# Kernel tuning notes

Hardware: AMD Instinct MI355X
Metric: run time of the kernel (lower is better)

The kernel has to match this reference:

```python
import math
import jax, jax.numpy as jnp
from jax import lax
import numpy as np

D_MODEL = 1024
BATCH = 4
SEQ = 8192
DEPTH = 2

CONV_WIDTH = D_MODEL // 4
CONV_KSIZE = 31
ML_HEADS = 4
ML_HEAD_DIM = D_MODEL // 16
ML_WIDTH = ML_HEADS * ML_HEAD_DIM
ML_QK_CONV = 4
ML_CHUNK = 128
DA_HEADS = 4
DA_QK_DIM = D_MODEL // 16
DA_V_DIM = 2 * DA_QK_DIM
DA_WIDTH = DA_HEADS * DA_V_DIM
Q_BLOCK = 128
D_FF = 4 * D_MODEL
SPLIT_SIZES = (CONV_WIDTH, CONV_WIDTH,
               2 * ML_WIDTH, ML_WIDTH, ML_WIDTH,
               ML_HEADS, ML_HEADS,
               DA_HEADS * 2 * DA_QK_DIM, DA_HEADS * 2 * DA_QK_DIM, DA_WIDTH)
SPLIT_POINTS = tuple(int(p) for p in np.cumsum(SPLIT_SIZES)[:-1])
D_IN_PROJ = sum(SPLIT_SIZES)
DEEPNORM_ALPHA = (2 * DEPTH) ** 0.25
DEEPNORM_BETA = (8 * DEPTH) ** -0.25
LN_EPS = 1e-5


def layer_norm(x, g, b=None):
    xf = x.astype(jnp.float32)
    mu = jnp.mean(xf, axis=-1, keepdims=True)
    var = jnp.mean(jnp.square(xf - mu), axis=-1, keepdims=True)
    y = ((xf - mu) * lax.rsqrt(var + LN_EPS)).astype(x.dtype) * g
    return y if b is None else y + b


def rms_norm(x, g):
    xf = x.astype(jnp.float32)
    y = xf * lax.rsqrt(jnp.mean(jnp.square(xf), axis=-1, keepdims=True) + LN_EPS)
    return y.astype(x.dtype) * g


def causal_depthwise_conv(x, w, b):
    ksize, ch = w.shape
    y = lax.conv_general_dilated(x, w[:, None, :].astype(x.dtype), window_strides=(1,),
                                 padding=((ksize - 1, 0),),
                                 dimension_numbers=('NWC', 'WIO', 'NWC'),
                                 feature_group_count=ch)
    return y + b


def mlstm_chunkwise(q, k, v, log_i, log_f):
    bsz, nh, s, dh = q.shape
    nc = s // ML_CHUNK
    f32 = jnp.float32
    q = q.astype(f32).reshape(bsz, nh, nc, ML_CHUNK, dh)
    k = (k.astype(f32) * dh ** -0.5).reshape(bsz, nh, nc, ML_CHUNK, dh)
    v = v.astype(f32).reshape(bsz, nh, nc, ML_CHUNK, dh)
    log_i = log_i.astype(f32).reshape(bsz, nh, nc, ML_CHUNK)
    log_f = log_f.astype(f32).reshape(bsz, nh, nc, ML_CHUNK)
    b = jnp.cumsum(log_f, axis=-1)
    g = b[..., -1]
    w_end = g[..., None] - b + log_i
    m_loc = jnp.max(w_end, axis=-1)
    p_end = jnp.exp(w_end - m_loc[..., None])
    c_loc = jnp.einsum('bhcsv,bhcsk->bhcvk', p_end[..., None] * v, k)
    n_loc = jnp.einsum('bhcs,bhcsk->bhck', p_end, k)

    def step(carry, xs):
        c, n, m = carry
        g_c, m_c, c_c, n_c = xs
        m_new = jnp.maximum(g_c + m, m_c)
        a = jnp.exp(g_c + m - m_new)
        e = jnp.exp(m_c - m_new)
        c_new = a[..., None, None] * c + e[..., None, None] * c_c
        n_new = a[..., None] * n + e[..., None] * n_c
        return (c_new, n_new, m_new), (c, n, m)

    init = (jnp.zeros((bsz, nh, dh, dh), f32), jnp.zeros((bsz, nh, dh), f32),
            jnp.zeros((bsz, nh), f32))
    xs = (jnp.moveaxis(g, 2, 0), jnp.moveaxis(m_loc, 2, 0),
          jnp.moveaxis(c_loc, 2, 0), jnp.moveaxis(n_loc, 2, 0))
    _, (c_prev, n_prev, m_prev) = lax.scan(step, init, xs)
    c_prev = jnp.moveaxis(c_prev, 0, 2)
    n_prev = jnp.moveaxis(n_prev, 0, 2)
    m_prev = jnp.moveaxis(m_prev, 0, 2)

    causal = jnp.tril(jnp.ones((ML_CHUNK, ML_CHUNK), dtype=bool))
    d = jnp.where(causal, b[..., :, None] - b[..., None, :] + log_i[..., None, :], -jnp.inf)
    inter = b + m_prev[..., None]
    m_pos = jnp.maximum(inter, jnp.max(d, axis=-1))
    a_inter = jnp.exp(inter - m_pos)
    sc = jnp.einsum('bhcjd,bhcsd->bhcjs', q, k) * jnp.exp(d - m_pos[..., None])
    num = (a_inter[..., None] * jnp.einsum('bhcvk,bhcjk->bhcjv', c_prev, q)
           + jnp.einsum('bhcjs,bhcsv->bhcjv', sc, v))
    den = a_inter * jnp.einsum('bhck,bhcjk->bhcj', n_prev, q) + jnp.sum(sc, axis=-1)
    h = num / jnp.maximum(jnp.abs(den), jnp.exp(-m_pos))[..., None]
    return h.reshape(bsz, nh, s, dh)


def diff_attention(q, k, v, lam, norm_g):
    bsz, s, nh, _, dk = q.shape
    dv = v.shape[-1]
    nqb = s // Q_BLOCK
    scale = dk ** -0.5
    kh = k.transpose(0, 2, 3, 1, 4)
    vh = v.transpose(0, 2, 1, 3)
    qb = q.transpose(0, 2, 3, 1, 4).reshape(bsz, nh, 2, nqb, Q_BLOCK, dk).transpose(3, 0, 1, 2, 4, 5)
    kpos = jnp.arange(s)

    def block(args):
        q_blk, i = args
        sc = jnp.einsum('bhmqd,bhmkd->bhmqk', q_blk, kh).astype(jnp.float32) * scale
        qpos = i * Q_BLOCK + jnp.arange(Q_BLOCK)
        sc = jnp.where(kpos[None, :] <= qpos[:, None], sc, -jnp.inf)
        p = jax.nn.softmax(sc, axis=-1)
        w = p[:, :, 0] - lam * p[:, :, 1]
        return jnp.einsum('bhqk,bhkv->bhqv', w.astype(vh.dtype), vh)

    o = lax.map(block, (qb, jnp.arange(nqb)))
    o = o.transpose(1, 0, 3, 2, 4).reshape(bsz, s, nh, dv)
    return rms_norm(o, norm_g)


def hybrid_mixer(x, w_in, b_igate, b_fgate, conv_dw_w, conv_dw_b, conv_ln_g, conv_ln_b,
                 conv_pw_w, conv_pw_b, ml_conv_w, ml_conv_b, ml_norm_g,
                 lam_q1, lam_k1, lam_q2, lam_k2, da_norm_g, w_out, lambda_init):
    bsz, s, _ = x.shape
    u = x @ w_in
    (c_a, c_g, m_qk, m_v, m_o, m_i, m_f, d_q, d_k, d_v) = jnp.split(u, SPLIT_POINTS, axis=-1)

    y = c_a * jax.nn.sigmoid(c_g)
    y = causal_depthwise_conv(y, conv_dw_w, conv_dw_b)
    y = jax.nn.silu(layer_norm(y, conv_ln_g, conv_ln_b))
    y_conv = y @ conv_pw_w + conv_pw_b

    qk = jax.nn.silu(causal_depthwise_conv(m_qk, ml_conv_w, ml_conv_b))
    q_m, k_m = jnp.split(qk, 2, axis=-1)
    to_heads = lambda t: t.reshape(bsz, s, ML_HEADS, ML_HEAD_DIM).transpose(0, 2, 1, 3)
    log_i = (m_i + b_igate).astype(jnp.float32).transpose(0, 2, 1)
    log_f = jax.nn.log_sigmoid((m_f + b_fgate).astype(jnp.float32)).transpose(0, 2, 1)
    h = mlstm_chunkwise(to_heads(q_m), to_heads(k_m), to_heads(m_v), log_i, log_f)
    h = h.transpose(0, 2, 1, 3).astype(x.dtype) * jax.nn.sigmoid(m_o).reshape(bsz, s, ML_HEADS, ML_HEAD_DIM)
    y_ml = layer_norm(h, ml_norm_g.reshape(ML_HEADS, ML_HEAD_DIM)).reshape(bsz, s, ML_WIDTH)

    lam = (jnp.exp(jnp.sum(lam_q1.astype(jnp.float32) * lam_k1.astype(jnp.float32)))
           - jnp.exp(jnp.sum(lam_q2.astype(jnp.float32) * lam_k2.astype(jnp.float32)))
           + lambda_init)
    y_da = diff_attention(d_q.reshape(bsz, s, DA_HEADS, 2, DA_QK_DIM),
                          d_k.reshape(bsz, s, DA_HEADS, 2, DA_QK_DIM),
                          d_v.reshape(bsz, s, DA_HEADS, DA_V_DIM), lam, da_norm_g)
    y_da = (y_da * (1.0 - lambda_init)).reshape(bsz, s, DA_WIDTH)

    return jnp.concatenate([y_conv, y_ml, y_da], axis=-1) @ w_out


def setup_inputs(seed: int = 0) -> dict:
    key = jax.random.key(seed)
    ks = jax.random.split(key, 26)
    L = DEPTH
    nrm = lambda k, shape, scale: jax.random.normal(k, shape, jnp.float32) * scale
    x = nrm(ks[0], (BATCH, SEQ, D_MODEL), 1.0)
    w_in = nrm(ks[1], (L, D_MODEL, D_IN_PROJ), D_MODEL ** -0.5)
    b_igate = nrm(ks[2], (L, ML_HEADS), 0.1)
    b_fgate = (jnp.broadcast_to(jnp.linspace(3.0, 6.0, ML_HEADS, dtype=jnp.float32), (L, ML_HEADS))
               + nrm(ks[3], (L, ML_HEADS), 0.01))
    conv_dw_w = nrm(ks[4], (L, CONV_KSIZE, CONV_WIDTH), CONV_KSIZE ** -0.5)
    conv_dw_b = nrm(ks[5], (L, CONV_WIDTH), 0.01)
    conv_ln_g = 1.0 + nrm(ks[6], (L, CONV_WIDTH), 0.01)
    conv_ln_b = nrm(ks[7], (L, CONV_WIDTH), 0.01)
    conv_pw_w = nrm(ks[8], (L, CONV_WIDTH, CONV_WIDTH), CONV_WIDTH ** -0.5 * DEEPNORM_BETA)
    conv_pw_b = nrm(ks[9], (L, CONV_WIDTH), 0.01)
    ml_conv_w = nrm(ks[10], (L, ML_QK_CONV, 2 * ML_WIDTH), ML_QK_CONV ** -0.5)
    ml_conv_b = nrm(ks[11], (L, 2 * ML_WIDTH), 0.01)
    ml_norm_g = 1.0 + nrm(ks[12], (L, ML_WIDTH), 0.01)
    lam_q1 = nrm(ks[13], (L, DA_QK_DIM), 0.1)
    lam_k1 = nrm(ks[14], (L, DA_QK_DIM), 0.1)
    lam_q2 = nrm(ks[15], (L, DA_QK_DIM), 0.1)
    lam_k2 = nrm(ks[16], (L, DA_QK_DIM), 0.1)
    da_norm_g = 1.0 + nrm(ks[17], (L, DA_V_DIM), 0.01)
    w_out = nrm(ks[18], (L, D_MODEL, D_MODEL), D_MODEL ** -0.5 * DEEPNORM_BETA)
    ln1_g = 1.0 + nrm(ks[19], (L, D_MODEL), 0.01)
    ln1_b = nrm(ks[20], (L, D_MODEL), 0.01)
    w_up = nrm(ks[21], (L, D_MODEL, D_FF), D_MODEL ** -0.5 * DEEPNORM_BETA)
    w_down = nrm(ks[22], (L, D_FF, D_MODEL), D_FF ** -0.5 * DEEPNORM_BETA)
    ln2_g = 1.0 + nrm(ks[23], (L, D_MODEL), 0.01)
    ln2_b = nrm(ks[24], (L, D_MODEL), 0.01)
    return {'x': x, 'w_in': w_in, 'b_igate': b_igate, 'b_fgate': b_fgate,
            'conv_dw_w': conv_dw_w, 'conv_dw_b': conv_dw_b, 'conv_ln_g': conv_ln_g,
            'conv_ln_b': conv_ln_b, 'conv_pw_w': conv_pw_w, 'conv_pw_b': conv_pw_b,
            'ml_conv_w': ml_conv_w, 'ml_conv_b': ml_conv_b, 'ml_norm_g': ml_norm_g,
            'lam_q1': lam_q1, 'lam_k1': lam_k1, 'lam_q2': lam_q2, 'lam_k2': lam_k2,
            'da_norm_g': da_norm_g, 'w_out': w_out, 'ln1_g': ln1_g, 'ln1_b': ln1_b,
            'w_up': w_up, 'w_down': w_down, 'ln2_g': ln2_g, 'ln2_b': ln2_b}


def reference(x, w_in, b_igate, b_fgate, conv_dw_w, conv_dw_b, conv_ln_g, conv_ln_b,
              conv_pw_w, conv_pw_b, ml_conv_w, ml_conv_b, ml_norm_g,
              lam_q1, lam_k1, lam_q2, lam_k2, da_norm_g, w_out, ln1_g, ln1_b,
              w_up, w_down, ln2_g, ln2_b):
    for l in range(DEPTH):
        lambda_init = 0.8 - 0.6 * math.exp(-0.3 * l)
        h = hybrid_mixer(x, w_in[l], b_igate[l], b_fgate[l], conv_dw_w[l], conv_dw_b[l],
                         conv_ln_g[l], conv_ln_b[l], conv_pw_w[l], conv_pw_b[l],
                         ml_conv_w[l], ml_conv_b[l], ml_norm_g[l],
                         lam_q1[l], lam_k1[l], lam_q2[l], lam_k2[l], da_norm_g[l],
                         w_out[l], lambda_init)
        x = layer_norm(DEEPNORM_ALPHA * x + h, ln1_g[l], ln1_b[l])
        h = jnp.square(jax.nn.relu(x @ w_up[l])) @ w_down[l]
        x = layer_norm(DEEPNORM_ALPHA * x + h, ln2_g[l], ln2_b[l])
    return x
```

## Files before the change

### kernel.hip

```cpp
#include <hip/hip_runtime.h>
#include <hip/hip_cooperative_groups.h>
#include <cstdio>
#include <cstdint>
#include <cmath>
namespace cg = cooperative_groups;
namespace pg8 {
#define PG8_LAS __attribute__((address_space(3)))
typedef unsigned short bf16_t;
typedef short bf16x8 __attribute__((ext_vector_type(8)));
typedef float f32x4 __attribute__((ext_vector_type(4)));
typedef unsigned u32x4 __attribute__((ext_vector_type(4)));
constexpr int BM = 256, BK = 64, HALF = 128, HTB = HALF * BK * 2  , STAGE_BYTES = 8 * HTB, NXCD = 8, WGM = 8;

__host__ __device__ __forceinline__ int lds_byte(int r, int c) { const int st = (r >> 4) * 2 + (c >> 5), rr = r & 15, cc = c & 31, ob = rr * 64 + cc * 2; return st * 1024 + (ob ^ (((ob >> 9) & 1) << 5)); }
__host__ __device__ __forceinline__ void stage_rc(int b, int& R, int& C) { const int st = b / 1024, sb = b % 1024, swz = sb ^ (((sb >> 9) & 1) << 5); R = (st >> 1) * 16 + swz / 64; C = (st & 1) * 32 + (swz % 64) / 2; }
__host__ __device__ __forceinline__ int perm32(int rho) { const int n = rho >> 4, i = rho & 15; return 8 * (i >> 2) + 4 * n + (i & 3); }

struct Unit { int pm, pn; };
struct Gemm { const bf16_t* A; const bf16_t* Bt; int M, N, K; };

struct StaticOrder {
    int nM, nN, nwg, G, c;
    __host__ __device__ void init(int M, int N, int G_, int c_) { nM = M / BM; nN = N / BM; nwg = nM * nN; G = G_; c = c_; }
    __host__ __device__ bool next(int i, Unit& u) const {
// ... 123 lines not shown
            PG8_WAIT_V(6); PG8_BAR; PG8_MMA(1, 1, At, B1); PG8_BAR;
            PG8_LDB(B0, 1, 0); PG8_SCHED; PG8_LDA(At, 1, 0); PG8_STAGE(PG8_SA(0, 1), a2 + hstep, voffA);
            PG8_WAIT_L(8); PG8_BAR; PG8_WAIT_L(0); PG8_MMA(0, 0, At, B0); PG8_BAR; PG8_SCHED;
            PG8_LDB(B1, 1, 1); PG8_STAGE(PG8_SB(1, 0), b3, voffB);
            PG8_BAR; PG8_WAIT_L(0); PG8_MMA(0, 1, At, B1); PG8_BAR;
            PG8_LDA(At, 1, 1); PG8_STAGE(PG8_SA(1, 0), a3, voffA);
            PG8_BAR; PG8_WAIT_L(0); PG8_MMA(1, 0, At, B0); PG8_BAR; PG8_SCHED;
            PG8_STAGE(PG8_SB(1, 1), b3 + hstep, voffB);
            PG8_WAIT_V(6); PG8_BAR; PG8_MMA(1, 1, At, B1); PG8_BAR;
            }
        }
        if constexpr (ALIGN_EPI) { if (wr == 0) PG8_BAR; }
        if constexpr (!Epi::AFTER_DRAIN) { E(acc, cur, wr, wc, fr, fq); S.done(cur); }
        if (!has_next) break;
#pragma unroll
        for (int a = 0; a < 2; ++a)
#pragma unroll
            for (int b = 0; b < 2; ++b)
#pragma unroll
                for (int m = 0; m < 4; ++m)
#pragma unroll
                    for (int n = 0; n < 2; ++n) acc[a][b][m][n] = (f32x4){0.f, 0.f, 0.f, 0.f};
        cur = nxt; cA = nA; cB = nB; ++ui;
        if constexpr (ALIGN_EPI) { if (wr == 1) PG8_BAR; }
    }
    PG8_WAIT_V(0);
    if constexpr (!ALIGN_EPI) { if (wr == 0) PG8_BAR; }
    PG8_BAR;
    if constexpr (Epi::AFTER_DRAIN) { E.fused(acc, cur, wr, wc, fr, fq, lds, wid, lane); S.done(cur); }
#undef PG8_SA
#undef PG8_SB
#undef PG8_STAGE
#undef PG8_LDA
#undef PG8_LDB
#undef PG8_MMA
#undef PG8_WAIT_V
#undef PG8_WAIT_L
#undef PG8_BAR
#undef PG8_SCHED
}
}

#define LAS __attribute__((address_space(3)))
typedef unsigned short bf16_t;
typedef short bf16x8 __attribute__((ext_vector_type(8)));
typedef short s16x4 __attribute__((ext_vector_type(4)));
typedef float f32x4 __attribute__((ext_vector_type(4)));
typedef float f32x16 __attribute__((ext_vector_type(16)));
typedef unsigned u32x4 __attribute__((ext_vector_type(4)));
typedef unsigned u32x2 __attribute__((ext_vector_type(2)));

constexpr int BATCH = 4, SEQ = 8192, DM = 1024, M = BATCH * SEQ, NU = 3072, DFF = 4096, NIN = 3080;
constexpr float LN_EPS = 1e-5f;
constexpr float ALPHA = 1.4142135623730951f;
constexpr int NTHREADS = 512, NWAVES = 8;
constexpr int LDS_BYTES = 147456;

constexpr size_t MiB = 1u << 20;
constexpr size_t WS_CTL = 0, CTL_BYTES = 65536;
constexpr size_t WS_WIN = 2 * MiB, WS_WOUT = 14 * MiB, WS_WUP = 18 * MiB, WS_WDN = 34 * MiB, WS_PW = 50 * MiB, WS_WG = 50 * MiB + 512 * 1024;
constexpr size_t WS_G = 51 * MiB, WS_XB = 52 * MiB, WS_CAT = 116 * MiB, WS_U = 180 * MiB, WS_END = 436 * MiB;
constexpr size_t WS_CL = 372 * MiB, WS_CP = 392 * MiB, WS_MS = 402 * MiB;

constexpr int UC_CA = 0, UC_CG = 256, UC_MQK = 512, UC_MV = 1024, UC_MO = 1280, UC_DQ = 1536, UC_DK = 2048, UC_DV = 2560;

struct Args { const float* in[25]; float* out; unsigned char* ws; };

__device__ __forceinline__ float wave_sum(float v) {
#pragma unroll
    for (int o = 1; o < 64; o <<= 1) v += __shfl_xor(v, o);
    return v;
}
__device__ __forceinline__ unsigned pk_bf16(float lo, float hi) { typedef float f2 __attribute__((ext_vector_type(2))); typedef __bf16 b2 __attribute__((ext_vector_type(2))); f2 v = {lo, hi}; b2 b = __builtin_convertvector(v, b2); return __builtin_bit_cast(unsigned, b); }
__device__ __forceinline__ float bf_lo(unsigned u) { return __uint_as_float(u << 16); }
__device__ __forceinline__ float bf_hi(unsigned u) { return __uint_as_float(u & 0xffff0000u); }
__device__ __forceinline__ float bf2f(bf16_t h) { return __uint_as_float(((unsigned)h) << 16); }
__device__ __forceinline__ bf16_t f2bf(float f) { return (bf16_t)(pk_bf16(f, 0.f) & 0xffffu); }
__device__ __forceinline__ float sigmoidf_(float x) { return 1.f / (1.f + __expf(-x)); }
#define LDS_WAIT() asm volatile("s_waitcnt lgkmcnt(0)" ::: "memory")
__device__ __forceinline__ f32x4 mfma16(bf16x8 a, bf16x8 b, f32x4 c) { return __builtin_amdgcn_mfma_f32_16x16x32_bf16(a, b, c, 0, 0, 0); }
__device__ __forceinline__ f32x16 mfma32(bf16x8 a, bf16x8 b, f32x16 c) { return __builtin_amdgcn_mfma_f32_32x32x16_bf16(a, b, c, 0, 0, 0); }
__device__ __forceinline__ int crow(int r, int hi) { return (r & 3) + 8 * (r >> 2) + 4 * hi; }

__device__ __forceinline__ void transpose_item(const float* W, int ldw, int k0, int nsrc0, bf16_t* WT, int ldt, int ndst0, LAS float* scr, int lane) {
#pragma unroll 8
    for (int i = 0; i < 32; ++i) { const int kk = 2 * i + (lane >> 5); scr[kk * 33 + (lane & 31)] = W[(size_t)(k0 + kk) * ldw + nsrc0 + (lane & 31)]; }
    LDS_WAIT();
    const int c = lane & 7;
#pragma unroll
    for (int j = 0; j < 4; ++j) { const int n = (lane >> 3) + 8 * j; const LAS float* s = scr + (8 * c) * 33 + n;
        u32x4 o; o.x = pk_bf16(s[0 * 33], s[1 * 33]); o.y = pk_bf16(s[2 * 33], s[3 * 33]); o.z = pk_bf16(s[4 * 33], s[5 * 33]); o.w = pk_bf16(s[6 * 33], s[7 * 33]);
        *(u32x4*)(WT + (size_t)(ndst0 + n) * ldt + k0 + 8 * c) = o; }
    LDS_WAIT();
}

template <bool DO_LN, bool DO_GATES>
__device__ __forceinline__ void row_pass(const float* src, float* dstf, bf16_t* dstb, const float* g, const float* bt, const float* Wg, float* G, int gw, int ngw, int lane) {
    for (int m = gw; m < M; m += ngw) {
        const f32x4* xr = (const f32x4*)(src + (size_t)m * DM) + lane;
        f32x4 v[4];
#pragma unroll
        for (int j = 0; j < 4; ++j) v[j] = xr[64 * j];
        if (DO_LN) {
            float s = 0.f;
#pragma unroll
            for (int j = 0; j < 4; ++j) s += (v[j].x + v[j].y) + (v[j].z + v[j].w);
            const float mean = wave_sum(s) * (1.f / DM); float s2 = 0.f;
#pragma unroll
            for (int j = 0; j < 4; ++j) { v[j] = v[j] - mean; s2 += (v[j].x * v[j].x + v[j].y * v[j].y) + (v[j].z * v[j].z + v[j].w * v[j].w); }
            const float rstd = 1.f / sqrtf(wave_sum(s2) * (1.f / DM) + LN_EPS);
            f32x4* of = (f32x4*)(dstf + (size_t)m * DM) + lane;
#pragma unroll
            for (int j = 0; j < 4; ++j) { const f32x4 gg = ((const f32x4*)g)[lane + 64 * j], bb = ((const f32x4*)bt)[lane + 64 * j]; v[j] = v[j] * rstd * gg + bb; of[64 * j] = v[j]; }
        }
        u32x2* ob = (u32x2*)(dstb + (size_t)m * DM) + lane;
#pragma unroll
        for (int j = 0; j < 4; ++j) { u32x2 w; w.x = pk_bf16(v[j].x, v[j].y); w.y = pk_bf16(v[j].z, v[j].w); ob[64 * j] = w; }
        if (DO_GATES) {
            float keep = 0.f;
#pragma unroll
            for (int jg = 0; jg < 8; ++jg) { float s = 0.f;
#pragma unroll
                for (int j = 0; j < 4; ++j) { const f32x4 w = ((const f32x4*)(Wg + jg * DM))[lane + 64 * j]; s += (v[j].x * w.x + v[j].y * w.y) + (v[j].z * w.z + v[j].w * w.w); }
                s = wave_sum(s); if (lane == jg) keep = s; }
            if (lane < 8) G[(size_t)m * 8 + lane] = keep;
        }
    }
}

constexpr int AT_KB = 64 * 272, AT_VB = 64 * 256, AT_V0 = 2 * AT_KB;
__device__ __forceinline__ void attn_unit(LAS unsigned char* lds, const bf16_t* U, bf16_t* CAT, int b, int h, int qb, float lam, float out_scale, const float* gnorm, int tid) {
    asm volatile("" : "+v"(tid));
    const int lane = tid & 63, wid = __builtin_amdgcn_readfirstlane(tid >> 6), r32 = lane & 31, hi = lane >> 5;
    const int mp = wid >> 2, wq = wid & 3;
    const size_t rowbase = (size_t)b * SEQ;
    const int q0 = qb * 128 + wq * 32, qpos = q0 + r32;
    bf16x8 qf[4];
    { const bf16_t* qptr = U + (rowbase + qpos) * NU + UC_DQ + h * 128 + mp * 64 + hi * 8;
#pragma unroll
      for (int d0 = 0; d0 < 4; ++d0) qf[d0] = *(const bf16x8*)(qptr + 16 * d0); }
    const int nt = 2 * qb + 2;
    const bf16_t* kg = U + rowbase * NU + UC_DK + h * 128;
    const bf16_t* vg = U + rowbase * NU + UC_DV + h * 128;
    u32x4 kr[2], vr[2];
#define A_GLOADK(t) do { _Pragma("unroll") for (int i_ = 0; i_ < 2; ++i_) { const int c_ = tid + 512 * i_, row_ = c_ >> 4, ch_ = c_ & 15; kr[i_] = *(const u32x4*)(kg + (size_t)(64 * (t) + row_) * NU + ch_ * 8); } } while (0)
#define A_GLOADV(t) do { _Pragma("unroll") for (int i_ = 0; i_ < 2; ++i_) { const int c_ = tid + 512 * i_, row_ = c_ >> 4, ch_ = c_ & 15; vr[i_] = *(const u32x4*)(vg + (size_t)(64 * (t) + row_) * NU + ch_ * 8); } } while (0)
#define A_STOREK(bs) do { _Pragma("unroll") for (int i_ = 0; i_ < 2; ++i_) { const int c_ = tid + 512 * i_, row_ = c_ >> 4, ch_ = c_ & 15; *(LAS u32x4*)(lds + (bs) * AT_KB + row_ * 272 + ch_ * 16) = kr[i_]; } } while (0)
#define A_STOREV(bs) do { _Pragma("unroll") for (int i_ = 0; i_ < 2; ++i_) { const int c_ = tid + 512 * i_, row_ = c_ >> 4, ch_ = c_ & 15; \
        *(LAS u32x4*)(lds + AT_V0 + (bs) * AT_VB + ((row_ >> 3) * 4 + (ch_ >> 2)) * 512 + (row_ & 7) * 64 + (ch_ & 3) * 16) = vr[i_]; } } while (0)
#define A_QK(S0, S1, bs) do { const LAS unsigned char* Kb_ = lds + (bs) * AT_KB + r32 * 272 + (mp * 64 + 8 * hi) * 2; \
        _Pragma("unroll") for (int r_ = 0; r_ < 16; ++r_) { S0[r_] = 0.f; S1[r_] = 0.f; } \
        _Pragma("unroll") for (int d0 = 0; d0 < 4; ++d0) { const bf16x8 k0f = *(const LAS bf16x8*)(Kb_ + d0 * 32); const bf16x8 k1f = *(const LAS bf16x8*)(Kb_ + 32 * 272 + d0 * 32); \
            S0 = mfma32(k0f, qf[d0], S0); S1 = mfma32(k1f, qf[d0], S1); } } while (0)
    f32x16 o[4];
#pragma unroll
    for (int k = 0; k < 4; ++k)
#pragma unroll
        for (int r = 0; r < 16; ++r) o[k][r] = 0.f;
    float m_run = -INFINITY, l_run = 0.f;
    const float C = 0.125f * 1.4426950408889634f;
    const int vboff = (4 * hi + ((lane & 15) >> 2)) * 64 + ((lane >> 4) & 1) * 32 + (lane & 3) * 8;
    A_GLOADK(0); A_GLOADV(0); A_STOREK(0); A_STOREV(0); A_GLOADK(1); A_STOREK(1); __syncthreads();
    f32x16 sc0, sc1, sn0, sn1;
    A_QK(sc0, sc1, 0);
    for (int t = 0; t < nt; ++t) {
        if (t + 2 < nt) A_GLOADK(t + 2);
// ... 351 lines not shown
            float y[8];
            { const f32x4 b0 = *(const f32x4*)(cb + c0), b1 = *(const f32x4*)(cb + c0 + 4); y[0] = b0.x; y[1] = b0.y; y[2] = b0.z; y[3] = b0.w; y[4] = b1.x; y[5] = b1.y; y[6] = b1.z; y[7] = b1.w; }
#pragma unroll
            for (int tp = 0; tp < 4; ++tp) {
                const u32x4 x = *(const LAS u32x4*)(lds + S3_P + (j + tp) * 272 + c * 16);
                const f32x4 w0 = *(const f32x4*)(cw + tp * 512 + c0), w1 = *(const f32x4*)(cw + tp * 512 + c0 + 4);
                y[0] += w0.x * bf_lo(x.x); y[1] += w0.y * bf_hi(x.x); y[2] += w0.z * bf_lo(x.y); y[3] += w0.w * bf_hi(x.y);
                y[4] += w1.x * bf_lo(x.z); y[5] += w1.y * bf_hi(x.z); y[6] += w1.z * bf_lo(x.w); y[7] += w1.w * bf_hi(x.w);
            }
            const float sc = (c < 8) ? 1.f : 0.125f;
#pragma unroll
            for (int e = 0; e < 8; ++e) y[e] = y[e] * sigmoidf_(y[e]) * sc;
            u32x4 w; w.x = pk_bf16(y[0], y[1]); w.y = pk_bf16(y[2], y[3]); w.z = pk_bf16(y[4], y[5]); w.w = pk_bf16(y[6], y[7]);
            *(LAS u32x4*)(lds + ((c < 8) ? S3_Q : S3_K) + j * 144 + (c & 7) * 16) = w;
        }
    }
    __syncthreads();
    {   ML_LAUNDER();
        const int j = 16 * wid + fr;
        bf16x8 qfr[2];
#pragma unroll
        for (int ks = 0; ks < 2; ++ks) qfr[ks] = *(const LAS bf16x8*)(lds + S3_Q + j * 144 + (32 * ks + 8 * fq) * 2);
        const float rowt = sROW[j]; float rs = 0.f;
#pragma unroll
        for (int sb = 0; sb < 8; ++sb) {
            f32x4 sacc = {0.f, 0.f, 0.f, 0.f};
#pragma unroll
            for (int ks = 0; ks < 2; ++ks) { const bf16x8 kf = *(const LAS bf16x8*)(lds + S3_K + (16 * sb + fr) * 144 + (32 * ks + 8 * fq) * 2); sacc = mfma16(kf, qfr[ks], sacc); }
            const int s0 = 16 * sb + 4 * fq; float p[4];
#pragma unroll
            for (int e = 0; e < 4; ++e) { const int s = s0 + e; const float v = sacc[e] * __expf(rowt + sCOL[s]); p[e] = (s <= j) ? v : 0.f; rs += p[e]; }
            u32x2 w; w.x = pk_bf16(p[0], p[1]); w.y = pk_bf16(p[2], p[3]);
            *(LAS u32x2*)(lds + S3_P + j * 272 + s0 * 2) = w;
        }
        rs += __shfl_xor(rs, 16); rs += __shfl_xor(rs, 32);
        if (fq == 0) sRS[j] = rs;
    }
    LDS_WAIT();
    {   ML_LAUNDER();
        f32x4 acc[5];
#pragma unroll
        for (int vb = 0; vb < 5; ++vb) acc[vb] = (f32x4){0.f, 0.f, 0.f, 0.f};
#pragma unroll
        for (int ks = 0; ks < 2; ++ks) {
            const bf16x8 qa = *(const LAS bf16x8*)(lds + S3_Q + (16 * wid + fr) * 144 + (32 * ks + 8 * fq) * 2);
#pragma unroll
            for (int vb = 0; vb < 5; ++vb) { const bf16x8 cf = *(const LAS bf16x8*)(lds + S3_CB + (16 * vb + fr) * 144 + (32 * ks + 8 * fq) * 2); acc[vb] = mfma16(qa, cf, acc[vb]); }
        }
        const int jb = 16 * wid + 4 * fq;
        float ai[4], den[4];
#pragma unroll
        for (int e = 0; e < 4; ++e) ai[e] = sAI[jb + e];
#pragma unroll
        for (int vb = 0; vb < 5; ++vb)
#pragma unroll
            for (int e = 0; e < 4; ++e) acc[vb][e] *= ai[e];
#pragma unroll
        for (int e = 0; e < 4; ++e) { const float nq = __shfl(acc[4][e], lane & 48); den[e] = nq + sRS[jb + e]; den[e] = fmaxf(fabsf(den[e]), sEN[jb + e]); }
#pragma unroll
        for (int ks = 0; ks < 4; ++ks) {
            const bf16x8 pa = *(const LAS bf16x8*)(lds + S3_P + (16 * wid + fr) * 272 + (32 * ks + 8 * fq) * 2);
#pragma unroll
            for (int vb = 0; vb < 4; ++vb) { const bf16x8 vf = *(const LAS bf16x8*)(lds + S3_VT + (16 * vb + fr) * 272 + (32 * ks + 8 * fq) * 2); acc[vb] = mfma16(pa, vf, acc[vb]); }
        }
#pragma unroll
        for (int e = 0; e < 4; ++e) {
            const size_t row = row0 + jb + e;
            float hv[4]; float s = 0.f;
#pragma unroll
            for (int vb = 0; vb < 4; ++vb) { const float og = sigmoidf_(bf2f(U[row * NU + UC_MO + 64 * h + 16 * vb + fr])); hv[vb] = acc[vb][e] / den[e] * og; s += hv[vb]; }
            s += __shfl_xor(s, 1); s += __shfl_xor(s, 2); s += __shfl_xor(s, 4); s += __shfl_xor(s, 8);
            const float mean = s * (1.f / 64.f); float q = 0.f;
#pragma unroll
            for (int vb = 0; vb < 4; ++vb) { hv[vb] -= mean; q += hv[vb] * hv[vb]; }
            q += __shfl_xor(q, 1); q += __shfl_xor(q, 2); q += __shfl_xor(q, 4); q += __shfl_xor(q, 8);
            const float rstd = 1.f / sqrtf(q * (1.f / 64.f) + LN_EPS);
#pragma unroll
            for (int vb = 0; vb < 4; ++vb) CAT[row * DM + 256 + 64 * h + 16 * vb + fr] = f2bf(hv[vb] * rstd * ng[64 * h + 16 * vb + fr]);
        }
    }
    __syncthreads();
}

template <int l> __device__ __forceinline__ void run_layer(const Args& args, LAS unsigned char* lds, cg::grid_group& grid) {
    const int G = gridDim.x, bx = blockIdx.x;
#define PHASE_IDS() int tid = threadIdx.x; asm volatile("" : "+v"(tid)); const int lane = tid & 63, wid = __builtin_amdgcn_readfirstlane(tid >> 6); const int gw = bx * NWAVES + wid, ngw = G * NWAVES; (void)lane; (void)gw; (void)ngw
    unsigned char* ws = args.ws;
    unsigned* ctl = (unsigned*)(ws + WS_CTL);
    bf16_t* WinT = (bf16_t*)(ws + WS_WIN); bf16_t* WoT = (bf16_t*)(ws + WS_WOUT); bf16_t* WupT = (bf16_t*)(ws + WS_WUP); bf16_t* WdT = (bf16_t*)(ws + WS_WDN);
    bf16_t* PwT = (bf16_t*)(ws + WS_PW); float* Wg = (float*)(ws + WS_WG); float* Gt = (float*)(ws + WS_G);
    bf16_t* XB = (bf16_t*)(ws + WS_XB); bf16_t* CAT = (bf16_t*)(ws + WS_CAT); bf16_t* Ub = (bf16_t*)(ws + WS_U); bf16_t* HID = (bf16_t*)(ws + WS_U);
    float* out = args.out;
    const float* x_in = args.in[0];
        {
            pg8::Gemm g{XB, WinT + (size_t)l * NU * DM, M, NU, DM}; pg8::StaticOrder S; S.init(M, NU, G, bx);
            pg8::EpiBf16<0> E{Ub, NU};
            pg8::gemm_phase<pg8::EpiBf16<0>, pg8::StaticOrder, true, true>(lds, g, S, E);
        }
        grid.sync();
        {
            PHASE_IDS();
            const float lam = ((const float*)ctl)[128 + l];
            const float linit = 0.8f - 0.6f * expf(-0.3f * (float)l);
            LAS int* sitem = (LAS int*)(lds + 140 * 1024);
            constexpr int N_S1 = 1024, N_SC = 16, N_AT = 1024, N_S3 = 1024, N_CV = 512;
            constexpr int E_S1 = N_S1, E_SC = E_S1 + N_SC, E_AT = E_SC + N_AT, E_S3 = E_AT + N_S3, E_CV = E_S3 + N_CV;
            float* CLb = (float*)(ws + WS_CL); bf16_t* CPb = (bf16_t*)(ws + WS_CP); float* MSb = (float*)(ws + WS_MS);
            unsigned* cnt1 = ctl + 1024 + l * 1024; unsigned* flag2 = ctl + 4096 + l * 1024;
#define FETCH_ITEM() do { if (tid == 0) sitem[0] = (int)atomicAdd(ctl + 64 * l, 1u); __syncthreads(); item = sitem[0]; __syncthreads(); } while (0)
            int item; FETCH_ITEM();
            while (item < E_S1) {
                const int bh = item & 15, ch = item >> 4;
                ml_stage1(lds, Ub, Gt, CLb, MSb, cnt1 + 64 * bh, bh, ch, args.in[2] + l * 4, args.in[3] + l * 4, args.in[10] + l * 2048, args.in[11] + l * 512, tid);
                FETCH_ITEM();
            }
            while (item < E_SC) {
                const int bh = item - E_S1;
                ml_scan(CLb, CPb, MSb, cnt1 + 64 * bh, flag2 + 64 * bh, bh, tid);
                FETCH_ITEM();
            }
            while (item < E_AT) {
                const int idx = item - E_SC; const int qb = 63 - (idx >> 4), bh = idx & 15;
                attn_unit(lds, Ub, CAT, bh >> 2, bh & 3, qb, lam, 1.f - linit, args.in[17] + l * 128, tid);
                FETCH_ITEM();
            }
            while (item < E_S3) {
                const int idx = item - E_AT; const int bh = idx & 15, ch = idx >> 4;
                ml_stage3(lds, Ub, Gt, CPb, MSb, flag2 + 64 * bh, CAT, bh, ch, args.in[2] + l * 4, args.in[3] + l * 4, args.in[10] + l * 2048, args.in[11] + l * 512, args.in[12] + l * 256, tid);
                FETCH_ITEM();
            }
            while (item < E_CV) {
                conv_unit(lds, Ub, CAT, item - E_S3, args.in[4] + l * 31 * 256, args.in[5] + l * 256, args.in[6] + l * 256, args.in[7] + l * 256, PwT + (size_t)l * 65536, args.in[9] + l * 256, tid);
                FETCH_ITEM();
            }
#undef FETCH_ITEM
        }
        grid.sync();
        {
            pg8::Gemm g{CAT, WoT + (size_t)l * DM * DM, M, DM, DM}; pg8::StaticOrder S; S.init(M, DM, G, bx);
            pg8::EpiRes E{(l == 0) ? x_in : (const float*)out, out, DM, ALPHA};
            pg8::gemm_phase<pg8::EpiRes, pg8::StaticOrder, true, true>(lds, g, S, E);
        }
        grid.sync();
        { PHASE_IDS(); row_pass<true, false>(out, out, XB, args.in[19] + l * DM, args.in[20] + l * DM, nullptr, nullptr, gw, ngw, lane); }
        grid.sync();
        {
            pg8::Gemm g{XB, WupT + (size_t)l * DFF * DM, M, DFF, DM}; pg8::StaticOrder S; S.init(M, DFF, G, bx);
            pg8::EpiBf16<2> E{HID, DFF};
            pg8::gemm_phase<pg8::EpiBf16<2>, pg8::StaticOrder, true, true>(lds, g, S, E);
        }
        grid.sync();
        {
            pg8::Gemm g{HID, WdT + (size_t)l * DM * DFF, M, DM, DFF}; pg8::StaticOrder S; S.init(M, DM, G, bx);
            pg8::EpiRes E{(const float*)out, out, DM, ALPHA};
            pg8::gemm_phase<pg8::EpiRes, pg8::StaticOrder, true, true>(lds, g, S, E);
        }
        grid.sync();
        { PHASE_IDS();
          if (l == 0) row_pass<true, true>(out, out, XB, args.in[23] + l * DM, args.in[24] + l * DM, Wg + 8 * DM, Gt, gw, ngw, lane);
          else row_pass<true, false>(out, out, XB, args.in[23] + l * DM, args.in[24] + l * DM, nullptr, nullptr, gw, ngw, lane); }
        if (l == 0) grid.sync();
}
#undef PHASE_IDS

__global__ void __launch_bounds__(NTHREADS) hymba_fwd(Args args) {
    extern __shared__ __attribute__((aligned(16))) unsigned char lds_raw[];
    LAS unsigned char* lds = (LAS unsigned char*)lds_raw;
    cg::grid_group grid = cg::this_grid();
    const int tid = threadIdx.x, lane = tid & 63, wid = __builtin_amdgcn_readfirstlane(tid >> 6);
    const int G = gridDim.x, bx = blockIdx.x;
    const int gw = bx * NWAVES + wid, ngw = G * NWAVES;
    unsigned char* ws = args.ws;
    unsigned* ctl = (unsigned*)(ws + WS_CTL);
    bf16_t* WinT = (bf16_t*)(ws + WS_WIN); bf16_t* WoT = (bf16_t*)(ws + WS_WOUT); bf16_t* WupT = (bf16_t*)(ws + WS_WUP); bf16_t* WdT = (bf16_t*)(ws + WS_WDN);
    bf16_t* PwT = (bf16_t*)(ws + WS_PW); float* Wg = (float*)(ws + WS_WG); float* Gt = (float*)(ws + WS_G);
    bf16_t* XB = (bf16_t*)(ws + WS_XB); bf16_t* CAT = (bf16_t*)(ws + WS_CAT); bf16_t* Ub = (bf16_t*)(ws + WS_U); bf16_t* HID = (bf16_t*)(ws + WS_U);
    float* out = args.out;
    const float* x_in = args.in[0];

    {
        LAS float* scr = (LAS float*)(lds + wid * 16384);
        constexpr int I_IN = 16 * 96, I_O = 16 * 32, I_UP = 16 * 128, I_DN = 64 * 32, I_PW = 4 * 8, I_L = I_IN + I_O + I_UP + I_DN + I_PW;
        for (int it = gw; it < 2 * I_L; it += ngw) {
            const int l = it / I_L; int r = it % I_L;
            if (r < I_IN) { const int kb = r / 96, nb = r % 96, n0 = 32 * nb; transpose_item(args.in[1] + (size_t)l * DM * NIN, NIN, 64 * kb, n0 + (n0 >= 1536 ? 8 : 0), WinT + (size_t)l * NU * DM, DM, n0, scr, lane); continue; } r -= I_IN;
            if (r < I_O) { const int kb = r / 32, nb = r % 32; transpose_item(args.in[18] + (size_t)l * DM * DM, DM, 64 * kb, 32 * nb, WoT + (size_t)l * DM * DM, DM, 32 * nb, scr, lane); continue; } r -= I_O;
            if (r < I_UP) { const int kb = r / 128, nb = r % 128; transpose_item(args.in[21] + (size_t)l * DM * DFF, DFF, 64 * kb, 32 * nb, WupT + (size_t)l * DFF * DM, DM, 32 * nb, scr, lane); continue; } r -= I_UP;
            if (r < I_DN) { const int kb = r / 32, nb = r % 32; transpose_item(args.in[22] + (size_t)l * DFF * DM, DM, 64 * kb, 32 * nb, WdT + (size_t)l * DM * DFF, DFF, 32 * nb, scr, lane); continue; } r -= I_DN;
            { const int kb = r / 8, nb = r % 8; transpose_item(args.in[8] + (size_t)l * 65536, 256, 64 * kb, 32 * nb, PwT + (size_t)l * 65536, 256, 32 * nb, scr, lane); }
        }
        for (int i = bx * NTHREADS + tid; i < 2 * 8 * DM; i += G * NTHREADS) { const int l = i >> 13, jg = (i >> 10) & 7, k = i & 1023; Wg[i] = args.in[1][(size_t)l * DM * NIN + (size_t)k * NIN + 1536 + jg]; }
        if (bx == 0 && wid == 0) {
#pragma unroll
            for (int l = 0; l < 2; ++l) {
                const float s1 = wave_sum(args.in[13][l * 64 + lane] * args.in[14][l * 64 + lane]);
                const float s2 = wave_sum(args.in[15][l * 64 + lane] * args.in[16][l * 64 + lane]);
                const float linit = 0.8f - 0.6f * expf(-0.3f * (float)l);
                if (lane == 0) ((float*)ctl)[128 + l] = expf(s1) - expf(s2) + linit;
            }
        }
    }
    grid.sync();
    row_pass<false, true>(x_in, nullptr, XB, nullptr, nullptr, Wg, Gt, gw, ngw, lane);
    grid.sync();

    run_layer<0>(args, lds, grid);
    run_layer<1>(args, lds, grid);
}

extern "C" void kernel_launch(void* const* d_in, const int* in_sizes, int n_in, void* d_out, int out_size, void* d_ws, size_t ws_size, hipStream_t stream) {
    static int grid = 0;
    if (grid == 0) {
        if (n_in != 25 || out_size != M * DM || ws_size < WS_END) { fprintf(stderr, "kernel_launch: unexpected shapes (n_in %d out %d ws %zu)\n", n_in, out_size, ws_size); grid = -1; return; }
        int dev = 0, cus = 0, per_cu = 0;
        hipGetDevice(&dev); hipDeviceGetAttribute(&cus, hipDeviceAttributeMultiprocessorCount, dev);
        if (hipFuncSetAttribute((const void*)hymba_fwd, hipFuncAttributeMaxDynamicSharedMemorySize, LDS_BYTES) != hipSuccess) { fprintf(stderr, "kernel_launch: hipFuncSetAttribute failed\n"); grid = -1; return; }
        if (hipOccupancyMaxActiveBlocksPerMultiprocessor(&per_cu, (const void*)hymba_fwd, NTHREADS, LDS_BYTES) != hipSuccess || per_cu < 1) { fprintf(stderr, "kernel_launch: occupancy query failed (%d)\n", per_cu); per_cu = 1; }
        (void)hipGetLastError();
        grid = cus * per_cu;
        if (grid > 256) grid = 256;
    }
    if (grid < 0) return;
    hipMemsetAsync((char*)d_ws + WS_CTL, 0, CTL_BYTES, stream);
    Args a{};
    for (int i = 0; i < 25; ++i) a.in[i] = (const float*)d_in[i];
    a.out = (float*)d_out; a.ws = (unsigned char*)d_ws;
    void* kargs[] = {&a};
    hipError_t e = hipLaunchCooperativeKernel((const void*)hymba_fwd, dim3(grid), dim3(NTHREADS), kargs, LDS_BYTES, stream);
    if (e != hipSuccess) fprintf(stderr, "cooperative launch failed: %s (grid %d)\n", hipGetErrorString(e), grid);
}
```

Before: 4.277 ms.

## Replace cooperative grid.sync with hierarchical per-XCD atomic barrier

Adds a two-level grid barrier: blocks first arrive on a per-XCD counter, then one leader per XCD arrives on a top-level counter, and release is broadcast through per-XCD generation words. It replaces most cooperative-groups grid.sync calls between phases in the persistent kernel, aiming to cut cross-die atomic traffic and barrier latency. It relies on hardware XCC id registers, spin loops with a timeout escape, and control words in the workspace that the existing memset must cover. A wrong count or memory ordering could cause hangs or races.

Result: faster. 3.992 ms (-6.7%).

```diff
diff --git a/kernel.hip b/kernel.hip
--- a/kernel.hip
+++ b/kernel.hip
@@ -229,6 +229,75 @@
 __device__ __forceinline__ f32x16 mfma32(bf16x8 a, bf16x8 b, f32x16 c) { return __builtin_amdgcn_mfma_f32_32x32x16_bf16(a, b, c, 0, 0, 0); }
 __device__ __forceinline__ int crow(int r, int hi) { return (r & 3) + 8 * (r >> 2) + 4 * hi; }
 
+typedef __attribute__((address_space(1))) unsigned gu32;
+#define XB_TMO      128
+#define XB_XCNT(j)  (256  + 64 * (j))
+#define XB_XSUB(j)  (1280 + 64 * (j))
+#define XB_XGEN(j)  (2304 + 64 * (j))
+#define XB_TOP      3328
+#define XB_TOPGEN   3392
+#define XCD_BAR_WORDS 3456
+#define XB_SPIN_CAP (1u << 18)
+
+__device__ __forceinline__ unsigned xb_ld(unsigned* p)              { return __hip_atomic_load(p, __ATOMIC_RELAXED, __HIP_MEMORY_SCOPE_AGENT); }
+__device__ __forceinline__ unsigned xb_add(unsigned* p, unsigned v) { return __hip_atomic_fetch_add(p, v, __ATOMIC_RELAXED, __HIP_MEMORY_SCOPE_AGENT); }
+__device__ __forceinline__ unsigned xb_xcc_id() { return (unsigned)__builtin_amdgcn_s_getreg((3 << 11) | 20) & 0xFu; }
+#define XB_SPIN(cond, bar) do { unsigned _sp = 0; while (cond) { __builtin_amdgcn_s_sleep(1); \
+    if ((++_sp & 255u) == 0u) { if (xb_ld(&(bar)[XB_TMO])) break; if (_sp > XB_SPIN_CAP) { atomicAdd(&(bar)[XB_TMO], 1u); break; } } } } while (0)
+
+struct XcdBarrier {
+    unsigned* bar; unsigned x;
+    volatile LAS unsigned* st;
+};
+
+__device__ __forceinline__ XcdBarrier xcd_barrier_post(unsigned* bar, volatile LAS unsigned* st) {
+    XcdBarrier b; b.bar = bar; b.x = xb_xcc_id(); b.st = st;
+    if (threadIdx.x == 0) (void)xb_add(&bar[XB_XCNT(b.x)], 1u);
+    return b;
+}
+__device__ __forceinline__ void xcd_barrier_complete(unsigned* bar, unsigned x, unsigned& nloc, unsigned& nx) {
+    const unsigned G = gridDim.x * gridDim.y * gridDim.z;
+    unsigned sum, cnt, mine, sp = 0u;
+    for (;;) {
+        sum = 0u; cnt = 0u; mine = 0u;
+#pragma unroll
+        for (unsigned j = 0; j < 16; ++j) { const unsigned c = xb_ld(&bar[XB_XCNT(j)]); sum += c; cnt += (c > 0u) ? 1u : 0u; mine = (j == x) ? c : mine; }
+        if (sum == G) break;
+        __builtin_amdgcn_s_sleep(1);
+        if ((++sp & 255u) == 0u) { if (xb_ld(&bar[XB_TMO])) break; if (sp > XB_SPIN_CAP) { atomicAdd(&bar[XB_TMO], 1u); break; } }
+    }
+    nloc = mine > 0u ? mine : 1u; nx = cnt > 0u ? cnt : 1u;
+}
+
+__device__ __forceinline__ void xcd_barrier(const XcdBarrier& b) {
+    asm volatile("s_waitcnt vmcnt(0)" ::: "memory");
+    __syncthreads();
+    if (threadIdx.x == 0) {
+        unsigned* bar = b.bar;
+        __builtin_amdgcn_s_waitcnt(0);
+        unsigned nloc = b.st[0], nx = b.st[1];
+        if (nloc == 0u) { xcd_barrier_complete(bar, b.x, nloc, nx); b.st[0] = nloc; b.st[1] = nx; }
+        const unsigned old = xb_add(&bar[XB_XSUB(b.x)], 1u);
+        const unsigned gen = old / nloc;
+        if (old + 1u == (gen + 1u) * nloc) {
+            __builtin_amdgcn_fence(__ATOMIC_RELEASE, "agent");
+            asm volatile("s_waitcnt vmcnt(0)" ::: "memory");
+            const unsigned og = xb_add(&bar[XB_TOP], 1u);
+            const unsigned tg = og / nx;
+            if (og + 1u == (tg + 1u) * nx) xb_add(&bar[XB_TOPGEN], 1u);
+            else XB_SPIN(xb_ld(&bar[XB_TOPGEN]) == tg, bar);
+            __builtin_amdgcn_fence(__ATOMIC_ACQUIRE, "agent");
+            xb_add(&bar[XB_XGEN(b.x)], 1u);
+            asm volatile("s_waitcnt vmcnt(0)" ::: "memory");
+        } else {
+            XB_SPIN(xb_ld(&bar[XB_XGEN(b.x)]) == gen, bar);
+            __builtin_amdgcn_fence(__ATOMIC_ACQUIRE, "agent");
+            asm volatile("s_waitcnt vmcnt(0)" ::: "memory");
+        }
+    }
+    __syncthreads();
+}
+
 __device__ __forceinline__ void transpose_item(const float* W, int ldw, int k0, int nsrc0, bf16_t* WT, int ldt, int ndst0, LAS float* scr, int lane) {
 #pragma unroll 8
     for (int i = 0; i < 32; ++i) { const int kk = 2 * i + (lane >> 5); scr[kk * 33 + (lane & 31)] = W[(size_t)(k0 + kk) * ldw + nsrc0 + (lane & 31)]; }
@@ -746,7 +815,7 @@
     __syncthreads();
 }
 
-template <int l> __device__ __forceinline__ void run_layer(const Args& args, LAS unsigned char* lds, cg::grid_group& grid) {
+template <int l> __device__ __forceinline__ void run_layer(const Args& args, LAS unsigned char* lds, const XcdBarrier& xbar) {
     const int G = gridDim.x, bx = blockIdx.x;
 #define PHASE_IDS() int tid = threadIdx.x; asm volatile("" : "+v"(tid)); const int lane = tid & 63, wid = __builtin_amdgcn_readfirstlane(tid >> 6); const int gw = bx * NWAVES + wid, ngw = G * NWAVES; (void)lane; (void)gw; (void)ngw
     unsigned char* ws = args.ws;
@@ -761,7 +830,7 @@
             pg8::EpiBf16<0> E{Ub, NU};
             pg8::gemm_phase<pg8::EpiBf16<0>, pg8::StaticOrder, true, true>(lds, g, S, E);
         }
-        grid.sync();
+        xcd_barrier(xbar);
         {
             PHASE_IDS();
             const float lam = ((const float*)ctl)[128 + l];
@@ -799,31 +868,31 @@
             }
 #undef FETCH_ITEM
         }
-        grid.sync();
+        xcd_barrier(xbar);
         {
             pg8::Gemm g{CAT, WoT + (size_t)l * DM * DM, M, DM, DM}; pg8::StaticOrder S; S.init(M, DM, G, bx);
             pg8::EpiRes E{(l == 0) ? x_in : (const float*)out, out, DM, ALPHA};
             pg8::gemm_phase<pg8::EpiRes, pg8::StaticOrder, true, true>(lds, g, S, E);
         }
-        grid.sync();
+        xcd_barrier(xbar);
         { PHASE_IDS(); row_pass<true, false>(out, out, XB, args.in[19] + l * DM, args.in[20] + l * DM, nullptr, nullptr, gw, ngw, lane); }
-        grid.sync();
+        xcd_barrier(xbar);
         {
             pg8::Gemm g{XB, WupT + (size_t)l * DFF * DM, M, DFF, DM}; pg8::StaticOrder S; S.init(M, DFF, G, bx);
             pg8::EpiBf16<2> E{HID, DFF};
             pg8::gemm_phase<pg8::EpiBf16<2>, pg8::StaticOrder, true, true>(lds, g, S, E);
         }
-        grid.sync();
+        xcd_barrier(xbar);
         {
             pg8::Gemm g{HID, WdT + (size_t)l * DM * DFF, M, DM, DFF}; pg8::StaticOrder S; S.init(M, DM, G, bx);
             pg8::EpiRes E{(const float*)out, out, DM, ALPHA};
             pg8::gemm_phase<pg8::EpiRes, pg8::StaticOrder, true, true>(lds, g, S, E);
         }
-        grid.sync();
+        xcd_barrier(xbar);
         { PHASE_IDS();
           if (l == 0) row_pass<true, true>(out, out, XB, args.in[23] + l * DM, args.in[24] + l * DM, Wg + 8 * DM, Gt, gw, ngw, lane);
           else row_pass<true, false>(out, out, XB, args.in[23] + l * DM, args.in[24] + l * DM, nullptr, nullptr, gw, ngw, lane); }
-        if (l == 0) grid.sync();
+        if (l == 0) xcd_barrier(xbar);
 }
 #undef PHASE_IDS
 
@@ -831,6 +900,10 @@
     extern __shared__ __attribute__((aligned(16))) unsigned char lds_raw[];
     LAS unsigned char* lds = (LAS unsigned char*)lds_raw;
     cg::grid_group grid = cg::this_grid();
+    volatile LAS unsigned* xst = (volatile LAS unsigned*)(lds + 141 * 1024);
+    if (threadIdx.x < 2) xst[threadIdx.x] = 0u;
+    __syncthreads();
+    const XcdBarrier xbar = xcd_barrier_post((unsigned*)(args.ws + WS_CTL) + 8192, xst);
     const int tid = threadIdx.x, lane = tid & 63, wid = __builtin_amdgcn_readfirstlane(tid >> 6);
     const int G = gridDim.x, bx = blockIdx.x;
     const int gw = bx * NWAVES + wid, ngw = G * NWAVES;
@@ -866,10 +939,10 @@
     }
     grid.sync();
     row_pass<false, true>(x_in, nullptr, XB, nullptr, nullptr, Wg, Gt, gw, ngw, lane);
-    grid.sync();
-
-    run_layer<0>(args, lds, grid);
-    run_layer<1>(args, lds, grid);
+    xcd_barrier(xbar);
+
+    run_layer<0>(args, lds, xbar);
+    run_layer<1>(args, lds, xbar);
 }
 
 extern "C" void kernel_launch(void* const* d_in, const int* in_sizes, int n_in, void* d_out, int out_size, void* d_ws, size_t ws_size, hipStream_t stream) {
```
